# Kernel tuning notes

Measured on AMD Instinct MI355X. Metric: run time of the kernel, lower is better.

The kernel has to match this reference:

```python
import jax, jax.numpy as jnp
from jax import lax

D_MODEL = 1024
BATCH = 16
SEQ = 4096
DEPTH = 4

GRID_W = 64
CTX_LEN = 256
N_MIXERS = 2
N_GLA_LAYERS = (DEPTH + 1) // 2
N_MLA_LAYERS = DEPTH // 2
EPS = 1e-6

GLA_HEADS = 4
GLA_DK = D_MODEL // 2 // GLA_HEADS
GLA_DV = D_MODEL // GLA_HEADS
GLA_GATE_RANK = 16
GLA_GATE_NORMALIZER = 16.0
GLA_CHUNK = 64
GLA_IN = 2 * GLA_HEADS * GLA_DK + 2 * GLA_HEADS * GLA_DV

MLA_HEADS = 8
MLA_NOPE = 128
MLA_ROPE = 64
MLA_QK = MLA_NOPE + MLA_ROPE
MLA_V = 128
MLA_Q_RANK = 384
MLA_KV_RANK = 256
MLA_DOWN = MLA_Q_RANK + MLA_KV_RANK + MLA_ROPE
ROPE_THETA = 10000.0
ROPE_FREQS = MLA_ROPE // 4
Q_BLOCK = 128

D_FF = 2816
CONV_W = 3


def rmsnorm(x, g):
    xf = x.astype(jnp.float32)
    y = xf * lax.rsqrt(jnp.mean(xf * xf, axis=-1, keepdims=True) + EPS)
    return (y * g.astype(jnp.float32)).astype(x.dtype)


def ada_modulation(cond, w, b):
    m = jax.nn.silu(cond) @ w + b
    return jnp.split(m, 6, axis=-1)


def modulate(x, g, shift, scale):
    return rmsnorm(x, g) * (1 + scale[..., None, :]) + shift[..., None, :]


def axial_rope_tables(length):
    rows = length // GRID_W
    t = jnp.arange(rows * GRID_W)
    row = (t // GRID_W).astype(jnp.float32)
    col = (t % GRID_W).astype(jnp.float32)
    inv = ROPE_THETA ** (-jnp.arange(ROPE_FREQS, dtype=jnp.float32) / ROPE_FREQS)
    ang = jnp.stack([row[:, None] * inv, col[:, None] * inv], axis=1)
    return jnp.cos(ang)[:, None], jnp.sin(ang)[:, None]


def apply_axial_rope(x, cos, sin):
    xr = x.astype(jnp.float32).reshape(*x.shape[:-1], 2, 2, ROPE_FREQS)
    x1, x2 = xr[..., 0, :], xr[..., 1, :]
    out = jnp.stack([x1 * cos - x2 * sin, x1 * sin + x2 * cos], axis=-2)
    return out.reshape(x.shape).astype(x.dtype)


def gla_project(h, w_in):
    B, L, _ = h.shape
    q, k, v, r = jnp.split(h @ w_in, [GLA_HEADS * GLA_DK, 2 * GLA_HEADS * GLA_DK,
                                      2 * GLA_HEADS * GLA_DK + GLA_HEADS * GLA_DV], axis=-1)
    q = q.reshape(B, L, GLA_HEADS, GLA_DK) * (GLA_DK ** -0.5)
    k = k.reshape(B, L, GLA_HEADS, GLA_DK)
    v = v.reshape(B, L, GLA_HEADS, GLA_DV)
    return q, k, v, r


def gla_log_decay(h, w1, w2, b):
    z = ((h @ w1) @ w2 + b).astype(jnp.float32)
    return (jax.nn.log_sigmoid(z) / GLA_GATE_NORMALIZER).reshape(*h.shape[:-1], GLA_HEADS, GLA_DK)


def gla_chunked(q, k, v, g, s0):
    B, L, H, _ = q.shape
    n = L // GLA_CHUNK
    def chunks(a):
        return a.reshape(B, n, GLA_CHUNK, H, a.shape[-1]).astype(jnp.float32)
    qc, kc, vc, gc = chunks(q), chunks(k), chunks(v), chunks(g)
    b = jnp.cumsum(gc, axis=2)
    b_last = b[:, :, -1:]
    q_dec = qc * jnp.exp(b)
    k_intra = kc * jnp.exp(-b)
    k_state = kc * jnp.exp(b_last - b)
    mask = jnp.tril(jnp.ones((GLA_CHUNK, GLA_CHUNK), dtype=bool))
    scores = jnp.where(mask, jnp.einsum('bnthd,bnshd->bnhts', q_dec, k_intra), 0.0)
    o_intra = jnp.einsum('bnhts,bnshv->bnthv', scores, vc)

    def step(S, xs):
        qd, ks, vv, bl = xs
        o = jnp.einsum('bthd,bhdv->bthv', qd, S)
        S = S * jnp.exp(bl)[..., None] + jnp.einsum('bthd,bthv->bhdv', ks, vv)
        return S, o

    xs = (jnp.moveaxis(q_dec, 1, 0), jnp.moveaxis(k_state, 1, 0),
          jnp.moveaxis(vc, 1, 0), jnp.moveaxis(b_last[:, :, 0], 1, 0))
    s_final, o_inter = lax.scan(step, s0.astype(jnp.float32), xs)
    o = o_intra + jnp.moveaxis(o_inter, 0, 1)
    return o.reshape(B, L, H, v.shape[-1]).astype(v.dtype), s_final


def gla_bidirectional(q, k, v, g_fwd, g_bwd, s_fwd0, s_bwd0):
    o_f, s_f = gla_chunked(q, k, v, g_fwd, s_fwd0)
    flip = lambda a: jnp.flip(a, axis=1)
    o_b, s_b = gla_chunked(flip(q), flip(k), flip(v), flip(g_bwd), s_bwd0)
    return o_f + flip(o_b), s_f, s_b


def gla_output(o, r, out_norm, w_out):
    B, L = o.shape[:2]
    o = rmsnorm(o, out_norm).reshape(B, L, GLA_HEADS * GLA_DV)
    return (o * jax.nn.silu(r)) @ w_out


def gla_mixer(h, hc, w_in, gate_w1, gate_w2, gate_b, out_norm, w_out, need_ctx_out):
    B = h.shape[0]
    s0 = jnp.zeros((B, GLA_HEADS, GLA_DK, GLA_DV), jnp.float32)
    qc, kc, vc, rc = gla_project(hc, w_in)
    gfc = gla_log_decay(hc, gate_w1[0], gate_w2[0], gate_b[0])
    gbc = gla_log_decay(hc, gate_w1[1], gate_w2[1], gate_b[1])
    oc, s_fwd, s_bwd = gla_bidirectional(qc, kc, vc, gfc, gbc, s0, s0)
    q, k, v, r = gla_project(h, w_in)
    gf = gla_log_decay(h, gate_w1[0], gate_w2[0], gate_b[0])
    gb = gla_log_decay(h, gate_w1[1], gate_w2[1], gate_b[1])
    o, _, _ = gla_bidirectional(q, k, v, gf, gb, s_fwd, s_bwd)
    out = gla_output(o, r, out_norm, w_out)
    out_c = gla_output(oc, rc, out_norm, w_out) if need_ctx_out else None
    return out, out_c


def split_norm(t, g):
    return jnp.concatenate([rmsnorm(t[..., :MLA_NOPE], g[:MLA_NOPE]),
                            rmsnorm(t[..., MLA_NOPE:], g[MLA_NOPE:])], axis=-1)


def mla_qkv(h, w_down, q_lora_norm, kv_lora_norm, w_uq, w_ukv, q_norm, k_norm, rope, want_q):
    B, L, _ = h.shape
    c_q, c_kv, k_pe = jnp.split(h @ w_down, [MLA_Q_RANK, MLA_Q_RANK + MLA_KV_RANK], axis=-1)
    kv = (rmsnorm(c_kv, kv_lora_norm) @ w_ukv).reshape(B, L, MLA_HEADS, MLA_NOPE + MLA_V)
    k_nope, v = kv[..., :MLA_NOPE], kv[..., MLA_NOPE:]
    k_nope = rmsnorm(k_nope, k_norm[:MLA_NOPE])
    k_pe = rmsnorm(k_pe, k_norm[MLA_NOPE:])[:, :, None, :]
    if rope is not None:
        k_pe = apply_axial_rope(k_pe, *rope)
    k = jnp.concatenate([k_nope, jnp.broadcast_to(k_pe, (B, L, MLA_HEADS, MLA_ROPE))], axis=-1)
    q = None
    if want_q:
        q = split_norm((rmsnorm(c_q, q_lora_norm) @ w_uq).reshape(B, L, MLA_HEADS, MLA_QK), q_norm)
        if rope is not None:
            q = jnp.concatenate([q[..., :MLA_NOPE], apply_axial_rope(q[..., MLA_NOPE:], *rope)], axis=-1)
    return q, k, v


def block_softmax_attention(q, k, v):
    B, L, H, Dh = q.shape
    nb = L // Q_BLOCK
    scale = Dh ** -0.5
    qb = jnp.moveaxis(q.reshape(B, nb, Q_BLOCK, H, Dh), 1, 0)
    def one(qblk):
        s = jnp.einsum('bqhd,bkhd->bhqk', qblk, k).astype(jnp.float32) * scale
        p = jax.nn.softmax(s, axis=-1).astype(v.dtype)
        return jnp.einsum('bhqk,bkhv->bqhv', p, v)
    o = lax.map(one, qb)
    return jnp.moveaxis(o, 0, 1).reshape(B, L, H, v.shape[-1])


def mla_mixer(h, hc, w_down, q_lora_norm, kv_lora_norm, w_uq, w_ukv, q_norm, k_norm, w_out, rope, need_ctx_out):
    B, L, _ = h.shape
    qc, kc, vc = mla_qkv(hc, w_down, q_lora_norm, kv_lora_norm, w_uq, w_ukv, q_norm, k_norm, None, need_ctx_out)
    q, k, v = mla_qkv(h, w_down, q_lora_norm, kv_lora_norm, w_uq, w_ukv, q_norm, k_norm, rope, True)
    o = block_softmax_attention(q, jnp.concatenate([kc, k], axis=1), jnp.concatenate([vc, v], axis=1))
    out = o.reshape(B, L, MLA_HEADS * MLA_V) @ w_out
    out_c = None
    if need_ctx_out:
        oc = block_softmax_attention(qc, kc, vc)
        out_c = oc.reshape(B, hc.shape[1], MLA_HEADS * MLA_V) @ w_out
    return out, out_c


def depthwise_conv3(u, w, b):
    up = jnp.pad(u, ((0, 0), (1, 1), (0, 0)))
    return up[:, :-2] * w[0] + up[:, 1:-1] * w[1] + up[:, 2:] * w[2] + b


def conv_ffn(h, w_up, conv_w, conv_b, w_down):
    u = depthwise_conv3(h @ w_up, conv_w, conv_b)
    a, g = jnp.split(u, 2, axis=-1)
    return (jax.nn.silu(g) * a) @ w_down


def setup_inputs(seed: int = 0) -> dict:
    key = jax.random.key(seed)
    ks = jax.random.split(key, 32)
    nrm = lambda k, shape, s: jax.random.normal(k, shape, jnp.float32) * s
    gain = lambda k, shape: 1.0 + 0.05 * jax.random.normal(k, shape, jnp.float32)
    return {
        'x': nrm(ks[0], (BATCH, SEQ, D_MODEL), 1.0),
        'c': nrm(ks[1], (BATCH, D_MODEL), 1.0),
        'ctx': nrm(ks[2], (BATCH, CTX_LEN, D_MODEL), 1.0),
        'c_ctx': nrm(ks[3], (D_MODEL,), 1.0),
        'w_ada': nrm(ks[4], (DEPTH, D_MODEL, 6 * D_MODEL), 0.5 * D_MODEL ** -0.5),
        'b_ada': nrm(ks[5], (DEPTH, 6 * D_MODEL), 0.02),
        'norm_mix': gain(ks[6], (DEPTH, D_MODEL)),
        'norm_ffn': gain(ks[7], (DEPTH, D_MODEL)),
        'gla_w_in': nrm(ks[8], (N_GLA_LAYERS, D_MODEL, GLA_IN), D_MODEL ** -0.5),
        'gla_gate_w1': nrm(ks[9], (N_GLA_LAYERS, 2, D_MODEL, GLA_GATE_RANK), D_MODEL ** -0.5),
        'gla_gate_w2': nrm(ks[10], (N_GLA_LAYERS, 2, GLA_GATE_RANK, GLA_HEADS * GLA_DK), GLA_GATE_RANK ** -0.5),
        'gla_gate_b': nrm(ks[11], (N_GLA_LAYERS, 2, GLA_HEADS * GLA_DK), 0.1),
        'gla_out_norm': gain(ks[12], (N_GLA_LAYERS, GLA_DV)),
        'gla_w_out': nrm(ks[13], (N_GLA_LAYERS, GLA_HEADS * GLA_DV, D_MODEL), (GLA_HEADS * GLA_DV) ** -0.5),
        'mla_w_down': nrm(ks[14], (N_MLA_LAYERS, D_MODEL, MLA_DOWN), D_MODEL ** -0.5),
        'mla_q_lora_norm': gain(ks[15], (N_MLA_LAYERS, MLA_Q_RANK)),
        'mla_kv_lora_norm': gain(ks[16], (N_MLA_LAYERS, MLA_KV_RANK)),
        'mla_w_uq': nrm(ks[17], (N_MLA_LAYERS, MLA_Q_RANK, MLA_HEADS * MLA_QK), MLA_Q_RANK ** -0.5),
        'mla_w_ukv': nrm(ks[18], (N_MLA_LAYERS, MLA_KV_RANK, MLA_HEADS * (MLA_NOPE + MLA_V)), MLA_KV_RANK ** -0.5),
        'mla_q_norm': gain(ks[19], (N_MLA_LAYERS, MLA_QK)),
        'mla_k_norm': gain(ks[20], (N_MLA_LAYERS, MLA_QK)),
        'mla_w_out': nrm(ks[21], (N_MLA_LAYERS, MLA_HEADS * MLA_V, D_MODEL), (MLA_HEADS * MLA_V) ** -0.5),
        'ffn_w_up': nrm(ks[22], (DEPTH, D_MODEL, 2 * D_FF), D_MODEL ** -0.5),
        'ffn_conv_w': nrm(ks[23], (DEPTH, CONV_W, 2 * D_FF), CONV_W ** -0.5),
        'ffn_conv_b': nrm(ks[24], (DEPTH, 2 * D_FF), 0.02),
        'ffn_w_down': nrm(ks[25], (DEPTH, D_FF, D_MODEL), D_FF ** -0.5),
    }


def reference(x, c, ctx, c_ctx, w_ada, b_ada, norm_mix, norm_ffn,
              gla_w_in, gla_gate_w1, gla_gate_w2, gla_gate_b, gla_out_norm, gla_w_out,
              mla_w_down, mla_q_lora_norm, mla_kv_lora_norm, mla_w_uq, mla_w_ukv,
              mla_q_norm, mla_k_norm, mla_w_out,
              ffn_w_up, ffn_conv_w, ffn_conv_b, ffn_w_down):
    rope = axial_rope_tables(x.shape[1])
    xc = ctx
    for i in range(DEPTH):
        last = i == DEPTH - 1
        j = i // N_MIXERS
        sh1, sc1, g1, sh2, sc2, g2 = ada_modulation(c, w_ada[i], b_ada[i])
        csh1, csc1, cg1, csh2, csc2, cg2 = ada_modulation(c_ctx, w_ada[i], b_ada[i])
# ... rest of the reference not shown
```

## Files before the change

### kernel.hip

```cpp
#include <hip/hip_runtime.h>
#include <hip/hip_cooperative_groups.h>
#include <cstdio>
#include <cstdint>
namespace cg = cooperative_groups;

#ifndef MK_MULTI
#define MK_MULTI 0
#endif

#define LAS __attribute__((address_space(3)))
#define DI __device__ __forceinline__
typedef unsigned short bf16_t;
typedef short bf16x8 __attribute__((ext_vector_type(8)));
typedef short s16x4 __attribute__((ext_vector_type(4)));
typedef float f32x2 __attribute__((ext_vector_type(2)));
typedef float f32x4 __attribute__((ext_vector_type(4)));
typedef float f32x16 __attribute__((ext_vector_type(16)));
typedef unsigned u32x2 __attribute__((ext_vector_type(2)));
typedef unsigned u32x4 __attribute__((ext_vector_type(4)));

constexpr int DM = 1024, NB = 16, SEQ = 4096, CTXL = 256;
constexpr int TL = NB * SEQ, TC = NB * CTXL, MR = TL + TC;
constexpr int KEYS = CTXL + SEQ;
constexpr int DFF = 2816, DFFH = 1408;
constexpr int NTHREADS = 512;
constexpr int LDS_BYTES = 131072 + 12288 + 2 * 5120 + 6144;
constexpr int WIMG_F = 3072, PREW_F = 3072 + 2 * 1280;
constexpr int XCH_OFF = 131072;
constexpr int NPH = 43;

constexpr size_t SZ_GIN = 3328ull * 1024 * 2, SZ_SQ = 1024ull * 1024 * 2, SZ_MDOWN = 768ull * 1024 * 2, SZ_MUQ = 1536ull * 384 * 2,
                 SZ_MUKV = 2048ull * 256 * 2, SZ_FUP = 5632ull * 1024 * 2, SZ_FDOWN = 1024ull * 2816 * 2;
constexpr size_t WS_GIN = 0;
constexpr size_t WS_GOUT = WS_GIN + 2 * SZ_GIN;
constexpr size_t WS_MDOWN = WS_GOUT + 2 * SZ_SQ;
constexpr size_t WS_MUQ = WS_MDOWN + 2 * SZ_MDOWN;
constexpr size_t WS_MUKV = WS_MUQ + 2 * SZ_MUQ;
constexpr size_t WS_MOUT = WS_MUKV + 2 * SZ_MUKV;
constexpr size_t WS_FUP = WS_MOUT + 2 * SZ_SQ;
constexpr size_t WS_FDOWN = WS_FUP + 4 * SZ_FUP;
constexpr size_t WS_MOD = WS_FDOWN + 4 * SZ_FDOWN;
constexpr size_t SZ_MOD = 4ull * 17 * 6144 * 4;
constexpr size_t WS_RS = WS_MOD + ((SZ_MOD + 255) / 256) * 256;
constexpr size_t WS_SHW = WS_RS + 2ull * MR * 4;
constexpr size_t WS_XC = WS_SHW + 4ull * 2 * 17 * 5632 * 4;
constexpr size_t WS_H = WS_XC + (size_t)TC * 1024 * 4;
constexpr size_t WS_R = WS_H + (size_t)MR * 1024 * 2;
constexpr size_t WS_QK = WS_R;
constexpr size_t WS_VR = WS_QK + (size_t)MR * 1024 * 2;
constexpr size_t WS_LR = WS_VR + (size_t)MR * 2048 * 2;
constexpr int NCHI = NB * 2 * 4 * 68;
constexpr size_t WS_GQ = WS_LR + (size_t)MR * 32 * 4;
constexpr size_t WS_GK = WS_GQ + (size_t)NCHI * 64 * 128 * 2;
constexpr size_t WS_GP = WS_GK + (size_t)NCHI * 64 * 128 * 2;
constexpr size_t WS_GE = WS_GP + (size_t)NCHI * 64 * 64 * 2;
constexpr size_t WS_GLA_END = WS_GE + (size_t)NCHI * 128 * 4;
constexpr size_t WS_QRAW = WS_R;
constexpr size_t WS_DN = WS_R;
constexpr size_t WS_CQN = WS_QRAW + (size_t)MR * 1536 * 2;
constexpr size_t WS_CKVN = WS_CQN + (size_t)MR * 384 * 2;
constexpr size_t WS_KB = WS_CKVN + (size_t)MR * 256 * 2;
constexpr size_t WS_VB = WS_KB + (size_t)NB * KEYS * 1536 * 2;
constexpr size_t WS_MLA_END = WS_VB + (size_t)NB * KEYS * 1024 * 2;
constexpr size_t WS_ACT = WS_R;
constexpr size_t WS_HALO = WS_ACT + (size_t)MR * 2816 * 2;
constexpr size_t WS_XSA = WS_HALO + 272ull * 22 * 4 * 256 * 4;
constexpr size_t WS_FFN_END = WS_XSA + (size_t)MR * 1024 * 2;
constexpr size_t WS_END = WS_GLA_END > WS_MLA_END ? (WS_GLA_END > WS_FFN_END ? WS_GLA_END : WS_FFN_END) : (WS_MLA_END > WS_FFN_END ? WS_MLA_END : WS_FFN_END);
static_assert(WS_END <= (1ull << 30), "workspace over 1 GiB");

struct Params { const float* in[28]; int ph_lo, ph_hi; };

DI unsigned cvt_pk_bf16(float lo, float hi) { unsigned r; asm("v_cvt_pk_bf16_f32 %0, %1, %2" : "=v"(r) : "v"(lo), "v"(hi)); return r; }
DI float bf_lo(unsigned u) { return __uint_as_float(u << 16); }
DI float bf_hi(unsigned u) { return __uint_as_float(u & 0xffff0000u); }
DI bf16_t f2bf(float f) { return (bf16_t)(cvt_pk_bf16(f, 0.f) & 0xffffu); }
DI float wave_sum(float v) {
#pragma unroll
    for (int o = 32; o >= 1; o >>= 1) v += __shfl_xor(v, o);
    return v;
}
DI float silu_f(float v) { return v * __builtin_amdgcn_rcpf(1.0f + __expf(-v)); }
DI int crow(int r, int hi) { return (r & 3) + 8 * (r >> 2) + 4 * hi; }
DI int tid_opq() { int t = threadIdx.x; asm volatile("" : "+v"(t)); return t; }
DI int opq(int i) { asm volatile("" : "+s"(i)); return i; }

namespace pg8 {
constexpr int BM = 256, BK = 64, HALF = 128, HTB = HALF * BK * 2, STAGE_BYTES = 8 * HTB, NXCD = 8, WGM = 8;
DI int lds_byte(int r, int c) { const int st = (r >> 4) * 2 + (c >> 5), rr = r & 15, cc = c & 31, ob = rr * 64 + cc * 2; return st * 1024 + (ob ^ (((ob >> 9) & 1) << 5)); }
DI void stage_rc(int b, int& R, int& C) { const int st = b / 1024, sb = b % 1024, swz = sb ^ (((sb >> 9) & 1) << 5); R = (st >> 1) * 16 + swz / 64; C = (st & 1) * 32 + (swz % 64) / 2; }
DI int perm32(int rho) { const int n = rho >> 4, i = rho & 15; return 8 * (i >> 2) + 4 * n + (i & 3); }
struct Unit { int pm, pn; };
struct Gemm { const bf16_t* A; const bf16_t* Bt; int M, N, K, lda, ldb; };
struct StaticOrder {
    int nM, nN, nwg, G, c;
    DI void init(int M, int N, int G_, int c_) { nM = M / BM; nN = N / BM; nwg = nM * nN; G = G_; c = c_; }
    DI bool next(int i, Unit& u) const {
        const long L = (long)i * G + c; if (L >= nwg) return false;
        int wgid = (int)L; { const int q = nwg / NXCD, r = nwg % NXCD, xcd = wgid % NXCD, off = wgid / NXCD; wgid = (xcd < r ? xcd * (q + 1) : r * (q + 1) + (xcd - r) * q) + off; }
        const int nig = WGM * nN, gid = wgid / nig, fm = gid * WGM, gsz = (nM - fm) < WGM ? (nM - fm) : WGM;
        u.pm = fm + ((wgid % nig) % gsz); u.pn = (wgid % nig) / gsz; return true;
    }
};

template <class Epi, int KIND>
DI void gemm_phase(LAS unsigned char* lds, const Gemm g, const StaticOrder& S, const Epi& E) {
    constexpr bool perm = Epi::template perm_of<KIND>();
    const int tid = tid_opq(), wid = __builtin_amdgcn_readfirstlane(tid >> 6), lane = tid & 63, wr = wid >> 2, wc = wid & 3, fr = lane & 15, fq = lane >> 4;
    const int K = g.K, nt = K / BK;
    unsigned voffA[2], voffB[2];
#pragma unroll
    for (int i = 0; i < 2; ++i) { int R, C; stage_rc(tid * 16 + i * 8192, R, C); const int Rb = perm ? ((R & ~31) + perm32(R & 31)) : R;
        voffA[i] = (unsigned)(R * g.lda + C) * 2u; voffB[i] = (unsigned)(Rb * g.ldb + C) * 2u; }
    const size_t kstep = (size_t)(BK * 2);
    const size_t hstepA = (size_t)HALF * g.lda * 2, hstepB = (size_t)HALF * g.ldb * 2;
    const size_t tstepA = 2 * hstepA, tstepB = 2 * hstepB;
    const unsigned ldsw = (unsigned)wid * 1024u;
    const int aoff = lds_byte(wr * 64 + fr, fq * 8), boff = lds_byte(wc * 32 + fr, fq * 8);
#define PG8_SA(b, h) (((b) * 2 + (h)) * HTB)
#define PG8_SB(b, h) ((4 + (b) * 2 + (h)) * HTB)
#define PG8_STAGE(bufoff, gbase, voff) do { _Pragma("unroll") for (int _i = 0; _i < 2; ++_i) \
        __builtin_amdgcn_global_load_lds((const unsigned*)((const char*)(gbase) + (voff)[_i]), (LAS unsigned*)(lds + (bufoff) + ldsw + _i * 8192), 16, 0, 0); } while (0)
#define PG8_LDA(dst, b, h) do { _Pragma("unroll") for (int m = 0; m < 4; ++m) _Pragma("unroll") for (int k = 0; k < 2; ++k) dst[m][k] = *(const LAS bf16x8*)(lds + PG8_SA(b, h) + aoff + m * 2048 + k * 1024); } while (0)
#define PG8_LDB(dst, b, h) do { _Pragma("unroll") for (int n = 0; n < 2; ++n) _Pragma("unroll") for (int k = 0; k < 2; ++k) dst[n][k] = *(const LAS bf16x8*)(lds + PG8_SB(b, h) + boff + n * 2048 + k * 1024); } while (0)
#define PG8_MMA(ai, bj, At, Bt) do { __builtin_amdgcn_s_setprio(1); _Pragma("unroll") for (int m = 0; m < 4; ++m) _Pragma("unroll") for (int n = 0; n < 2; ++n) _Pragma("unroll") for (int k = 0; k < 2; ++k) \
        acc[ai][bj][m][n] = __builtin_amdgcn_mfma_f32_16x16x32_bf16(Bt[n][k], At[m][k], acc[ai][bj][m][n], 0, 0, 0); __builtin_amdgcn_s_setprio(0); } while (0)
#define PG8_WAIT_V(n) asm volatile("s_waitcnt vmcnt(" #n ")" ::: "memory")
#define PG8_WAIT_L(n) asm volatile("s_waitcnt lgkmcnt(" #n ")" ::: "memory")
#define PG8_BAR __builtin_amdgcn_s_barrier()
#define PG8_SCHED __builtin_amdgcn_sched_barrier(0)
    Unit cur, nxt; int ui = 0;
    if (!S.next(0, cur)) return;
    f32x4 acc[2][2][4][2];
#pragma unroll
    for (int a = 0; a < 2; ++a)
#pragma unroll
        for (int b = 0; b < 2; ++b)
#pragma unroll
            for (int m = 0; m < 4; ++m)
#pragma unroll
                for (int n = 0; n < 2; ++n) acc[a][b][m][n] = (f32x4){0.f, 0.f, 0.f, 0.f};
    bf16x8 At[4][2], B0[2][2], B1[2][2];
    typename Epi::Pre pre;
    const char* cA = (const char*)g.A + (size_t)cur.pm * tstepA; const char* cB = (const char*)g.Bt + (size_t)cur.pn * tstepB;
    PG8_STAGE(PG8_SB(0, 0), cB, voffB); PG8_STAGE(PG8_SA(0, 0), cA, voffA); PG8_STAGE(PG8_SB(0, 1), cB + hstepB, voffB); PG8_STAGE(PG8_SA(0, 1), cA + hstepA, voffA);
    if (wr == 1) PG8_BAR;
    PG8_WAIT_V(4); PG8_BAR;
    PG8_STAGE(PG8_SB(1, 0), cB + kstep, voffB); PG8_STAGE(PG8_SA(1, 0), cA + kstep, voffA); PG8_STAGE(PG8_SB(1, 1), cB + hstepB + kstep, voffB);
    PG8_WAIT_V(6); PG8_BAR;
    for (;;) {
        const bool has_next = S.next(ui + 1, nxt);
        const char* nA = has_next ? (const char*)g.A + (size_t)nxt.pm * tstepA : cA; const char* nB = has_next ? (const char*)g.Bt + (size_t)nxt.pn * tstepB : cB;
        E.template prefetch<KIND>(pre, cur, wr, wc, fr, fq, ui & 1);
        for (int t = 0; t < nt; t += 2) {
            const bool last = (t == nt - 2);
            const char* a1 = cA + (size_t)(t + 1) * kstep;
            const char* a2 = last ? nA : cA + (size_t)(t + 2) * kstep; const char* b2 = last ? nB : cB + (size_t)(t + 2) * kstep;
            const char* a3 = a2 + kstep; const char* b3 = b2 + kstep;
            PG8_LDB(B0, 0, 0); PG8_SCHED; PG8_LDA(At, 0, 0); PG8_STAGE(PG8_SA(1, 1), a1 + hstepA, voffA);
            PG8_WAIT_L(8); PG8_BAR; PG8_WAIT_L(0); PG8_MMA(0, 0, At, B0); PG8_BAR; PG8_SCHED;
            PG8_LDB(B1, 0, 1); PG8_STAGE(PG8_SB(0, 0), b2, voffB);
            PG8_BAR; PG8_WAIT_L(0); PG8_MMA(0, 1, At, B1); PG8_BAR;
            PG8_LDA(At, 0, 1); PG8_STAGE(PG8_SA(0, 0), a2, voffA);
            PG8_BAR; PG8_WAIT_L(0); PG8_MMA(1, 0, At, B0); PG8_BAR; PG8_SCHED;
            PG8_STAGE(PG8_SB(0, 1), b2 + hstepB, voffB);
            PG8_WAIT_V(6); PG8_BAR; PG8_MMA(1, 1, At, B1); PG8_BAR;
            PG8_LDB(B0, 1, 0); PG8_SCHED; PG8_LDA(At, 1, 0); PG8_STAGE(PG8_SA(0, 1), a2 + hstepA, voffA);
            PG8_WAIT_L(8); PG8_BAR; PG8_WAIT_L(0); PG8_MMA(0, 0, At, B0); PG8_BAR; PG8_SCHED;
            PG8_LDB(B1, 1, 1); PG8_STAGE(PG8_SB(1, 0), b3, voffB);
            PG8_BAR; PG8_WAIT_L(0); PG8_MMA(0, 1, At, B1); PG8_BAR;
            PG8_LDA(At, 1, 1); PG8_STAGE(PG8_SA(1, 0), a3, voffA);
            PG8_BAR; PG8_WAIT_L(0); PG8_MMA(1, 0, At, B0); PG8_BAR; PG8_SCHED;
            PG8_STAGE(PG8_SB(1, 1), b3 + hstepB, voffB);
            PG8_WAIT_V(6); PG8_BAR; PG8_MMA(1, 1, At, B1); PG8_BAR;
        }
        E.template run<KIND>(acc, pre, cur, wr, wc, fr, fq, ui & 1);
        if (!has_next) break;
#pragma unroll
        for (int a = 0; a < 2; ++a)
#pragma unroll
            for (int b = 0; b < 2; ++b)
#pragma unroll
                for (int m = 0; m < 4; ++m)
#pragma unroll
                    for (int n = 0; n < 2; ++n) acc[a][b][m][n] = (f32x4){0.f, 0.f, 0.f, 0.f};
        cur = nxt; cA = nA; cB = nB; ++ui;
    }
    PG8_WAIT_V(0);
    if (wr == 0) PG8_BAR;
    PG8_BAR;
#undef PG8_SA
#undef PG8_SB
#undef PG8_STAGE
#undef PG8_LDA
#undef PG8_LDB
#undef PG8_MMA
#undef PG8_WAIT_V
#undef PG8_WAIT_L
// ... 671 lines not shown
    constexpr float C = SCALE * 1.4426950408889634f;
    float pmax = p0[0];
#pragma unroll
    for (int r = 1; r < 16; ++r) pmax = fmaxf(pmax, p0[r]);
#pragma unroll
    for (int r = 0; r < 16; ++r) pmax = fmaxf(pmax, p1[r]);
    { auto rr = __builtin_amdgcn_permlane32_swap(__float_as_uint(pmax), __float_as_uint(pmax), false, false);
      pmax = fmaxf(__uint_as_float(rr[0]), __uint_as_float(rr[1])); }
    if (__builtin_expect(__all(pmax - m_reg <= THR / SCALE), 1)) { mn = m_reg; alpha = 1.f; }
    else { mn = fmaxf(m_reg, pmax); alpha = __builtin_amdgcn_exp2f((m_reg - mn) * C); m_reg = mn; }
    const float mnC = -mn * C;
#pragma unroll
    for (int r = 0; r < 16; ++r) p0[r] = fmaf(p0[r], C, mnC);
#pragma unroll
    for (int r = 0; r < 16; ++r) p1[r] = fmaf(p1[r], C, mnC);
#pragma unroll
    for (int r = 0; r < 16; ++r) p0[r] = __builtin_amdgcn_exp2f(p0[r]);
}
DI void finishSM(f32x16& p0, f32x16& p1, float alpha, float& l_reg, bf16x8& pa0, bf16x8& pa1, bf16x8& pa2, bf16x8& pa3) {
#pragma unroll
    for (int r = 0; r < 16; ++r) p1[r] = __builtin_amdgcn_exp2f(p1[r]);
    float ps = 0;
#pragma unroll
    for (int r = 0; r < 16; ++r) ps += p0[r];
#pragma unroll
    for (int r = 0; r < 16; ++r) ps += p1[r];
    { auto rr = __builtin_amdgcn_permlane32_swap(__float_as_uint(ps), __float_as_uint(ps), false, false);
      ps = __uint_as_float(rr[0]) + __uint_as_float(rr[1]); }
    l_reg = l_reg * alpha + ps;
#define PK4(P, BASE, OUT) do { unsigned a0 = cvtpk(P[BASE + 0], P[BASE + 1]), a1 = cvtpk(P[BASE + 2], P[BASE + 3]);   \
    unsigned b0 = cvtpk(P[BASE + 4], P[BASE + 5]), b1 = cvtpk(P[BASE + 6], P[BASE + 7]);                              \
    auto r0 = __builtin_amdgcn_permlane32_swap(a0, b0, false, false); auto r1 = __builtin_amdgcn_permlane32_swap(a1, b1, false, false); \
    u32x4 w = {r0[0], r1[0], r0[1], r1[1]}; OUT = *reinterpret_cast<bf16x8*>(&w); } while (0)
    PK4(p0, 0, pa0); PK4(p0, 8, pa1); PK4(p1, 0, pa2); PK4(p1, 8, pa3);
#undef PK4
}
DI void qkt(f32x16& p0, f32x16& p1, const char* Ks, const bf16x8* qr, int r32, int hi) {
#pragma unroll
    for (int r = 0; r < 16; ++r) { p0[r] = 0.f; p1[r] = 0.f; }
#pragma unroll
    for (int d0 = 0; d0 < 12; ++d0) { const int cb = (d0 * 16 + hi * 8) * 2;
        const bf16x8 b0 = *reinterpret_cast<const bf16x8*>(Ks + KSWZ(r32, cb));
        const bf16x8 b1 = *reinterpret_cast<const bf16x8*>(Ks + KSWZ(32 + r32, cb));
        p0 = __builtin_amdgcn_mfma_f32_32x32x16_bf16(b0, qr[d0], p0, 0, 0, 0);
        p1 = __builtin_amdgcn_mfma_f32_32x32x16_bf16(b1, qr[d0], p1, 0, 0, 0); }
}
DI int v_st(int k, int c) { const int kk = (k & ~0xC) | ((k & 4) << 1) | ((k & 8) >> 1); return ((kk >> 3) * 4 + (c >> 5)) * 512 + ((kk & 7) * 32 + (c & 31)) * 2; }
DI int v_rd_base(int lane) { return ((lane & 3) << 3) | (((lane >> 2) & 3) << 6) | (((lane >> 4) & 1) << 5) | (((lane >> 5) & 1) << 8); }
constexpr int v_rd_off(int d0, int ks, int half) { return d0 * 512 + ks * 4096 + half * 2048; }
template <int OFF> DI s16x4 tr_read(int vb) { s16x4 r; asm volatile("ds_read_b64_tr_b16 %0, %1 offset:%2" : "=&v"(r) : "v"(vb), "i"(OFF) : "memory"); return r; }
template <int D0> DI void pv_one(f32x16& od, int vb, bf16x8 pa0, bf16x8 pa1, bf16x8 pa2, bf16x8 pa3) {
    const s16x4 l0 = tr_read<v_rd_off(D0, 0, 0)>(vb), h0 = tr_read<v_rd_off(D0, 0, 1)>(vb), l1 = tr_read<v_rd_off(D0, 1, 0)>(vb), h1 = tr_read<v_rd_off(D0, 1, 1)>(vb);
    const s16x4 l2 = tr_read<v_rd_off(D0, 2, 0)>(vb), h2 = tr_read<v_rd_off(D0, 2, 1)>(vb), l3 = tr_read<v_rd_off(D0, 3, 0)>(vb), h3 = tr_read<v_rd_off(D0, 3, 1)>(vb);
    asm volatile("s_waitcnt lgkmcnt(0)" ::: "memory"); SBAR();
#define PK(L, H) (bf16x8){L[0], L[1], L[2], L[3], H[0], H[1], H[2], H[3]}
    od = __builtin_amdgcn_mfma_f32_32x32x16_bf16(pa0, PK(l0, h0), od, 0, 0, 0);
    od = __builtin_amdgcn_mfma_f32_32x32x16_bf16(pa1, PK(l1, h1), od, 0, 0, 0);
    od = __builtin_amdgcn_mfma_f32_32x32x16_bf16(pa2, PK(l2, h2), od, 0, 0, 0);
    od = __builtin_amdgcn_mfma_f32_32x32x16_bf16(pa3, PK(l3, h3), od, 0, 0, 0);
#undef PK
}
DI void pv_d0(f32x16* o, int vb, bf16x8 pa0, bf16x8 pa1, bf16x8 pa2, bf16x8 pa3) {
    pv_one<0>(o[0], vb, pa0, pa1, pa2, pa3); pv_one<1>(o[1], vb, pa0, pa1, pa2, pa3); pv_one<2>(o[2], vb, pa0, pa1, pa2, pa3); pv_one<3>(o[3], vb, pa0, pa1, pa2, pa3);
}
DI void attn_body(const bf16_t* __restrict__ Qb, const bf16_t* __restrict__ Kh, const bf16_t* __restrict__ Vh, bf16_t* __restrict__ Ob, int seq, char* lds) {
    const int tid = tid_opq(), wid = tid >> 6, lane = tid & 63, r32 = lane & 31, hi = lane >> 5;
    char* V_lds = lds; char* K_lds = lds + 2 * SHM_V;
    float* wsf = (float*)(lds + 2 * SHM_V + 2 * SHM_K) + wid * 64; float* li_l = wsf; float* al_l = wsf + 32;
    float m_reg = -1e30f, l_reg = 0; f32x16 o[4]; bf16x8 qr[12];
#pragma unroll
    for (int d = 0; d < 4; ++d)
#pragma unroll
        for (int r = 0; r < 16; ++r) o[d][r] = 0.f;
    const bf16_t* Qw = Qb + (long)(wid * QBLK + r32) * LDQ + hi * 8;
#pragma unroll
    for (int d0 = 0; d0 < 12; ++d0) qr[d0] = *reinterpret_cast<const bf16x8*>(Qw + d0 * 16);
    const int sr = tid >> 4, sc = (tid & 15) * 8, vst0 = v_st(sr, sc), vst1 = v_st(32 + sr, sc);
    const int pr = tid >> 3, pc = 128 + (tid & 7) * 8;
    const int vb0 = (int)(uintptr_t)V_lds + v_rd_base(lane);
    bf16x8 vs0, vs1, ks0, ks1, kp;
#define SLOAD(k0) do { vs0 = *reinterpret_cast<const bf16x8*>(&Vh[(long)((k0) + sr) * LDV + sc]); vs1 = *reinterpret_cast<const bf16x8*>(&Vh[(long)((k0) + 32 + sr) * LDV + sc]); \
    ks0 = *reinterpret_cast<const bf16x8*>(&Kh[(long)((k0) + sr) * LDK + sc]); ks1 = *reinterpret_cast<const bf16x8*>(&Kh[(long)((k0) + 32 + sr) * LDK + sc]); \
    kp = *reinterpret_cast<const bf16x8*>(&Kh[(long)((k0) + pr) * LDK + pc]); } while (0)
#define SWRITE(b) do { *(bf16x8*)(V_lds + (b) * SHM_V + vst0) = vs0; *(bf16x8*)(V_lds + (b) * SHM_V + vst1) = vs1; \
    *(bf16x8*)(K_lds + (b) * SHM_K + KSWZ(sr, sc * 2)) = ks0; *(bf16x8*)(K_lds + (b) * SHM_K + KSWZ(32 + sr, sc * 2)) = ks1; \
    *(bf16x8*)(K_lds + (b) * SHM_K + KSWZ(pr, pc * 2)) = kp; } while (0)
#define RESC(a) do { if (__any((a) < 1.f)) { if (hi == 0) al_l[r32] = (a); asm volatile("s_waitcnt lgkmcnt(0)" ::: "memory"); \
    _Pragma("unroll") for (int d = 0; d < 4; ++d) _Pragma("unroll") for (int r = 0; r < 16; ++r) o[d][r] *= al_l[crow(r, hi)]; } } while (0)
    f32x16 p0, p1; float mn, al; bf16x8 pa0, pa1, pa2, pa3; const int NT = seq / KVBLK;
    SLOAD(0); asm volatile("s_waitcnt vmcnt(0)" ::: "memory"); SWRITE(0); __syncthreads();
    for (int j = 0; j < NT; ++j) {
        const int cb = j & 1;
        if (j + 1 < NT) SLOAD((j + 1) * KVBLK);
        SBAR(); qkt(p0, p1, K_lds + cb * SHM_K, qr, r32, hi);
        partialSM(p0, p1, m_reg, mn, al);
        finishSM(p0, p1, al, l_reg, pa0, pa1, pa2, pa3);
        RESC(al); SBAR();
        pv_d0(o, vb0 + cb * (int)SHM_V, pa0, pa1, pa2, pa3);
        if (j + 1 < NT) { asm volatile("s_waitcnt vmcnt(0)" ::: "memory"); SWRITE(cb ^ 1); }
        __syncthreads();
    }
    if (hi == 0) li_l[r32] = l_reg; asm volatile("s_waitcnt lgkmcnt(0)" ::: "memory");
    float rli[16];
#pragma unroll
    for (int r = 0; r < 16; ++r) rli[r] = __builtin_amdgcn_rcpf(li_l[crow(r, hi)]);
    bf16_t* Ow = Ob + (long)(wid * QBLK) * LDO;
#pragma unroll
    for (int r = 0; r < 16; ++r) { const int orow = crow(r, hi);
#pragma unroll
        for (int d0 = 0; d0 < 4; ++d0) Ow[(long)orow * LDO + d0 * 32 + r32] = f2bf(o[d0][r] * rli[r]); }
#undef SLOAD
#undef SWRITE
#undef RESC
}
#undef KSWZ
#undef SBAR
}

DI void attn_phase(const bf16_t* Q, const bf16_t* KB, const bf16_t* VB, bf16_t* O, char* lds) {
    for (int it = blockIdx.x; it < 2048 + 128; it += gridDim.x) {
        int b, h, qrow0, seq;
        if (it < 2048) { b = it >> 7; h = (it >> 4) & 7; qrow0 = b * SEQ + (it & 15) * 256; seq = KEYS; }
        else { const int j = it - 2048; b = j >> 3; h = j & 7; qrow0 = TL + b * CTXL; seq = CTXL; }
        att::attn_body(Q + (size_t)qrow0 * 1536 + h * 192, KB + (size_t)b * KEYS * 1536 + h * 192, VB + (size_t)b * KEYS * 1024 + h * 128,
                       O + (size_t)qrow0 * 1024 + h * 128, seq, lds);
        __syncthreads();
    }
}

DI void fixup_phase(const float* halo, const float* cw, const float* cb, bf16_t* act) {
    const int gtid = blockIdx.x * NTHREADS + tid_opq(), gstride = gridDim.x * NTHREADS;
    for (int idx = gtid; idx < 272 * 22 * 64; idx += gstride) {
        const int c4 = (idx & 31) * 4, which = (idx >> 5) & 1, t = idx >> 6, pn = t % 22, pm = t / 22;
        const float* hp = halo + (size_t)(pm * 22 + pn) * 4 * 256;
        const bool sfirst = pm >= 256 || (pm & 15) == 0, slast = pm >= 256 || (pm & 15) == 15;
        const f32x4 z4 = (f32x4){0.f, 0.f, 0.f, 0.f};
        f32x4 pa, pg, ca, cg_, na, ng; int row;
        if (which == 0) { row = pm * 256;
            if (sfirst) { pa = z4; pg = z4; } else { const float* q = halo + (size_t)((pm - 1) * 22 + pn) * 4 * 256 + 3 * 256; pa = *(const f32x4*)(q + c4); pg = *(const f32x4*)(q + 128 + c4); }
            ca = *(const f32x4*)(hp + c4); cg_ = *(const f32x4*)(hp + 128 + c4); na = *(const f32x4*)(hp + 256 + c4); ng = *(const f32x4*)(hp + 256 + 128 + c4);
        } else { row = pm * 256 + 255;
            pa = *(const f32x4*)(hp + 2 * 256 + c4); pg = *(const f32x4*)(hp + 2 * 256 + 128 + c4); ca = *(const f32x4*)(hp + 3 * 256 + c4); cg_ = *(const f32x4*)(hp + 3 * 256 + 128 + c4);
            if (slast) { na = z4; ng = z4; } else { const float* q = halo + (size_t)((pm + 1) * 22 + pn) * 4 * 256; na = *(const f32x4*)(q + c4); ng = *(const f32x4*)(q + 128 + c4); }
        }
        const int ch = pn * 128 + c4;
        const f32x4 w0a = *(const f32x4*)(cw + ch), w1a = *(const f32x4*)(cw + 5632 + ch), w2a = *(const f32x4*)(cw + 2 * 5632 + ch), ba = *(const f32x4*)(cb + ch);
        const f32x4 w0g = *(const f32x4*)(cw + 2816 + ch), w1g = *(const f32x4*)(cw + 5632 + 2816 + ch), w2g = *(const f32x4*)(cw + 2 * 5632 + 2816 + ch), bg = *(const f32x4*)(cb + 2816 + ch);
        const f32x4 av = w0a * pa + w1a * ca + w2a * na + ba, gv = w0g * pg + w1g * cg_ + w2g * ng + bg;
        u32x2 w; w.x = cvt_pk_bf16(silu_f(gv[0]) * av[0], silu_f(gv[1]) * av[1]); w.y = cvt_pk_bf16(silu_f(gv[2]) * av[2], silu_f(gv[3]) * av[3]);
        *(u32x2*)(act + (size_t)row * 2816 + ch) = w;
    }
}

__global__ void __launch_bounds__(NTHREADS) mega(Params p) {
    extern __shared__ __attribute__((aligned(16))) unsigned char smem[];
    LAS unsigned char* lds = (LAS unsigned char*)smem;
    cg::grid_group grid = cg::this_grid();

    for (int ph = p.ph_lo; ph < p.ph_hi; ++ph) {
        unsigned char* ws = (unsigned char*)p.in[opq(27)];
        float* const xout = (float*)p.in[opq(26)];
        float* mod = (float*)(ws + WS_MOD);
        float* xc = (float*)(ws + WS_XC);
        bf16_t* hbuf = (bf16_t*)(ws + WS_H);
        if (ph == 0) {
            prep_phase(p, lds);
#if defined(MK_DUP_OP) && MK_DUP_OP == 99
            grid.sync(); prep_phase(p, lds);
#endif
        } else {
            const int q = ph - 1, lp = q / 21; int r = q % 21; int layer, nmix;
            if (r < 10) { layer = 2 * lp; nmix = 6; } else { layer = 2 * lp + 1; r -= 10; nmix = 7; }
            const bool is_mla = layer & 1; const int j = layer >> 1;
            const float* modl = mod + (size_t)layer * 17 * 6144;
            const bool first = (layer == 0);
            int op = -1, gsel = 0, hf = 0;
            if (r < nmix) {
                if (!is_mla) { op = r == 0 ? 0 : r == 1 ? 2 : r == 2 ? 9 : r == 3 ? 3 : r == 4 ? 4 : 2; gsel = r == 1 ? 0 : 1; }
                else { op = r == 0 ? 0 : r == 1 ? 2 : r == 2 ? 5 : r == 3 ? 2 : r == 4 ? 6 : r == 5 ? 7 : 2; gsel = r == 1 ? 2 : r == 3 ? 3 : 5; }
            } else {
                const int f = r - nmix;
                op = f == 0 ? 1 : f == 2 ? 8 : 2; gsel = f == 1 ? 6 : 7;
            }
            if (op == 1 || (op == 0 && layer > 0)) continue;
#ifdef MK_DUP_OP
            for (int rep_ = 0; rep_ < ((op == MK_DUP_OP || (op == 2 && gsel == MK_DUP_OP - 100)) ? 2 : 1); ++rep_) {
            if (rep_) grid.sync();
#else
            {
#endif
            if (op == 0) {
                norm_phase(p.in[opq(0)], p.in[opq(2)], p.in[opq(6)], modl, 0, 1024, hbuf);
                shw_phase(ws, lds);
            } else if (op == 2) {
                const int ng = (gsel == 3) ? 2 : 1;
                for (int gi = 0; gi < ng; ++gi) {
                    pg8::Gemm g; Epi E; int kind = EPI_BF16;
                    E.ldc = 0; E.xch = (LAS float*)(lds + XCH_OFF); E.q0 = nullptr; E.q1 = nullptr; E.q2 = nullptr; E.q3 = nullptr; E.q4 = nullptr; E.q5 = nullptr;
                    float* const shw_mix = (float*)(ws + WS_SHW) + (size_t)(layer * 2) * 17 * 5632; float* const shw_ffn = shw_mix + 17 * 5632;
                    float* const rs0 = (float*)(ws + WS_RS); float* const rs1 = rs0 + MR;
                    g.M = MR;
                    const int gs = gsel + gi;
                    if (gs == 0) { g.A = hbuf; g.Bt = (const bf16_t*)(ws + WS_GIN + j * SZ_GIN); g.N = 3328; g.K = 1024; g.lda = 1024; g.ldb = 1024;
                        kind = EPI_GLA_IN; E.q0 = ws + WS_QK; E.ldc = 1024; E.q1 = ws + WS_LR; E.q2 = ws + WS_VR; if (!first) { E.q3 = rs1; E.q4 = shw_mix; } }
                    else if (gs == 1 || gs == 5) { g.A = hbuf; g.Bt = (const bf16_t*)(ws + (gs == 1 ? WS_GOUT : WS_MOUT) + j * SZ_SQ); g.N = 1024; g.K = 1024; g.lda = 1024; g.ldb = 1024;
                        kind = EPI_RESID; E.ldc = 0; E.q0 = (void*)(first ? p.in[opq(0)] : xout); E.q1 = (void*)(first ? p.in[opq(2)] : xc); E.q2 = xout; E.q3 = ws; E.q4 = (void*)modl; E.q5 = (void*)(p.in[opq(7)] + layer * 1024);
                        for (int i = blockIdx.x * NTHREADS + tid_opq(); i < MR; i += gridDim.x * NTHREADS) rs1[i] = 0.f; }
                    else if (gs == 2) { g.A = hbuf; g.Bt = (const bf16_t*)(ws + WS_MDOWN + j * SZ_MDOWN); g.N = 768; g.K = 1024; g.lda = 1024; g.ldb = 1024;
                        E.q0 = ws + WS_DN; E.ldc = 768; E.q3 = rs1; E.q4 = shw_mix; }
                    else if (gs == 3) { g.A = (const bf16_t*)(ws + WS_CQN); g.Bt = (const bf16_t*)(ws + WS_MUQ + j * SZ_MUQ); g.N = 1536; g.K = 384; g.lda = 384; g.ldb = 384;
                        E.q0 = ws + WS_QRAW; E.ldc = 1536; }
                    else if (gs == 4) { g.A = (const bf16_t*)(ws + WS_CKVN); g.Bt = (const bf16_t*)(ws + WS_MUKV + j * SZ_MUKV); g.N = 2048; g.K = 256; g.lda = 256; g.ldb = 256;
                        kind = EPI_UKV; E.q0 = ws + WS_KB; E.q1 = ws + WS_VB; }
                    else if (gs == 6) { g.A = (const bf16_t*)(ws + WS_XSA); g.Bt = (const bf16_t*)(ws + WS_FUP + (size_t)layer * SZ_FUP); g.N = 5632; g.K = 1024; g.lda = 1024; g.ldb = 1024;
                        kind = EPI_FFN_UP; E.q0 = ws + WS_ACT; E.ldc = 2816; E.q1 = (void*)(p.in[opq(23)] + (size_t)layer * 3 * 2 * DFF); E.q2 = (void*)(p.in[opq(24)] + (size_t)layer * 2 * DFF);
                        E.q3 = ws + WS_HALO; E.q4 = rs0; E.q5 = shw_ffn; }
                    else { g.A = (const bf16_t*)(ws + WS_ACT); g.Bt = (const bf16_t*)(ws + WS_FDOWN + (size_t)layer * SZ_FDOWN); g.N = 1024; g.K = 2816; g.lda = 2816; g.ldb = 2816;
                        kind = EPI_RESID; E.ldc = 1; E.q0 = xout; E.q1 = xc; E.q2 = xout; E.q3 = ws; E.q4 = (void*)modl; E.q5 = layer < 3 ? (void*)(p.in[opq(6)] + (layer + 1) * 1024) : nullptr;
                        for (int i = blockIdx.x * NTHREADS + tid_opq(); i < MR; i += gridDim.x * NTHREADS) rs0[i] = 0.f; }
                    pg8::StaticOrder S; S.init(g.M, g.N, (int)gridDim.x, (int)blockIdx.x);
                    if (kind == EPI_BF16) pg8::gemm_phase<Epi, EPI_BF16>(lds, g, S, E);
                    else if (kind == EPI_GLA_IN) pg8::gemm_phase<Epi, EPI_GLA_IN>(lds, g, S, E);
                    else if (kind == EPI_RESID) pg8::gemm_phase<Epi, EPI_RESID>(lds, g, S, E);
                    else if (kind == EPI_UKV) pg8::gemm_phase<Epi, EPI_UKV>(lds, g, S, E);
                    else pg8::gemm_phase<Epi, EPI_FFN_UP>(lds, g, S, E);
                    __syncthreads();
                }
            } else if (op == 3) {
                scan_phase((const bf16_t*)(ws + WS_VR), (const bf16_t*)(ws + WS_GQ), (const bf16_t*)(ws + WS_GK), (const bf16_t*)(ws + WS_GP), (const float*)(ws + WS_GE),
                           hbuf, (bf16_t*)(ws + WS_QK), lds);
            } else if (op == 9) {
                gateprep_phase((const bf16_t*)(ws + WS_QK), (const float*)(ws + WS_LR), p.in[opq(10)] + (size_t)j * 2 * 16 * 512, p.in[opq(11)] + (size_t)j * 2 * 512,
                               (bf16_t*)(ws + WS_GQ), (bf16_t*)(ws + WS_GK), (bf16_t*)(ws + WS_GP), (float*)(ws + WS_GE), lds);
            } else if (op == 4) {
                glapost_phase(hbuf, (const bf16_t*)(ws + WS_QK), (const bf16_t*)(ws + WS_VR), p.in[opq(12)] + j * 256, hbuf);
            } else if (op == 5) {
                mlamid_phase((const bf16_t*)(ws + WS_DN), p.in[opq(15)] + j * 384, p.in[opq(16)] + j * 256, p.in[opq(20)] + j * 192, (bf16_t*)(ws + WS_CQN), (bf16_t*)(ws + WS_CKVN), (bf16_t*)(ws + WS_KB));
            } else if (op == 6) {
                qkprep_phase((bf16_t*)(ws + WS_QRAW), (bf16_t*)(ws + WS_KB), p.in[opq(19)] + j * 192, p.in[opq(20)] + j * 192);
            } else if (op == 7) {
                attn_phase((const bf16_t*)(ws + WS_QRAW), (const bf16_t*)(ws + WS_KB), (const bf16_t*)(ws + WS_VB), hbuf, (char*)smem);
            } else if (op == 8) {
                fixup_phase((const float*)(ws + WS_HALO), p.in[opq(23)] + (size_t)layer * 3 * 2 * DFF, p.in[opq(24)] + (size_t)layer * 2 * DFF, (bf16_t*)(ws + WS_ACT));
            }
            }
        }
        if (ph + 1 < p.ph_hi) grid.sync();
    }
}

extern "C" void kernel_launch(void* const* d_in, const int* in_sizes, int n_in, void* d_out, int out_size, void* d_ws, size_t ws_size, hipStream_t stream) {
    static int grid = 0;
    if (grid == 0) {
        if (n_in != 26 || ws_size < WS_END) { fprintf(stderr, "kernel_launch: n_in %d ws %zu (need %zu)\n", n_in, ws_size, (size_t)WS_END); grid = -1; return; }
        int dev = 0, cus = 0, per_cu = 0;
        hipGetDevice(&dev);
        hipDeviceGetAttribute(&cus, hipDeviceAttributeMultiprocessorCount, dev);
        if (hipFuncSetAttribute((const void*)mega, hipFuncAttributeMaxDynamicSharedMemorySize, LDS_BYTES) != hipSuccess) { fprintf(stderr, "kernel_launch: hipFuncSetAttribute failed\n"); grid = -1; return; }
        if (hipOccupancyMaxActiveBlocksPerMultiprocessor(&per_cu, (const void*)mega, NTHREADS, LDS_BYTES) != hipSuccess || per_cu < 1) { fprintf(stderr, "kernel_launch: occupancy query %d\n", per_cu); per_cu = 1; }
        (void)hipGetLastError();
        grid = cus * per_cu;
        fprintf(stderr, "kernel_launch: grid %d (cus %d x %d)\n", grid, cus, per_cu);
    }
    if (grid < 0) return;
    Params p{};
    for (int i = 0; i < 26; ++i) p.in[i] = (const float*)d_in[i];
    p.in[26] = (const float*)d_out; p.in[27] = (const float*)d_ws;
#if MK_MULTI
    for (int ph = 0; ph < NPH; ++ph) {
        p.ph_lo = ph; p.ph_hi = ph + 1;
        hipLaunchKernelGGL(mega, dim3(grid), dim3(NTHREADS), LDS_BYTES, stream, p);
    }
#else
    p.ph_lo = 0; p.ph_hi = NPH;
    void* args[] = {&p};
    hipError_t e = hipLaunchCooperativeKernel((const void*)mega, dim3(grid), dim3(NTHREADS), args, LDS_BYTES, stream);
    if (e != hipSuccess) fprintf(stderr, "cooperative launch failed: %s (grid %d)\n", hipGetErrorString(e), grid);
#endif
}
```

Measured before the change: 14.91 ms.

## Replace cooperative grid.sync with hierarchical per-XCD atomic barrier

Swaps the cooperative-groups grid barrier between phases (after the first) for a custom two-level barrier. Blocks first arrive on a counter for their own XCD, then one representative per XCD meets at a top-level counter, with release and acquire fences at agent scope. The goal is to cut contention and latency across the 42 inter-phase barriers of the persistent kernel. It adds a memset of the barrier region on each launch, a spin timeout escape that could silently break synchronisation, and a dependence on the XCC_ID hardware register read.

```diff
diff --git a/kernel.hip b/kernel.hip
--- a/kernel.hip
+++ b/kernel.hip
@@ -24,7 +24,8 @@
 constexpr int KEYS = CTXL + SEQ;
 constexpr int DFF = 2816, DFFH = 1408;
 constexpr int NTHREADS = 512;
-constexpr int LDS_BYTES = 131072 + 12288 + 2 * 5120 + 6144;
+constexpr int XB_ST_OFF = 131072 + 12288 + 2 * 5120 + 6144;
+constexpr int LDS_BYTES = XB_ST_OFF + 16;
 constexpr int WIMG_F = 3072, PREW_F = 3072 + 2 * 1280;
 constexpr int XCH_OFF = 131072;
 constexpr int NPH = 43;
@@ -43,7 +44,8 @@
 constexpr size_t SZ_MOD = 4ull * 17 * 6144 * 4;
 constexpr size_t WS_RS = WS_MOD + ((SZ_MOD + 255) / 256) * 256;
 constexpr size_t WS_SHW = WS_RS + 2ull * MR * 4;
-constexpr size_t WS_XC = WS_SHW + 4ull * 2 * 17 * 5632 * 4;
+constexpr size_t WS_BAR = WS_SHW + 4ull * 2 * 17 * 5632 * 4;
+constexpr size_t WS_XC = WS_BAR + 16384;
 constexpr size_t WS_H = WS_XC + (size_t)TC * 1024 * 4;
 constexpr size_t WS_R = WS_H + (size_t)MR * 1024 * 2;
 constexpr size_t WS_QK = WS_R;
@@ -1021,10 +1023,76 @@
     }
 }
 
+
+#define XB_TMO      128
+#define XB_XCNT(j)  (256  + 64 * (j))
+#define XB_XSUB(j)  (1280 + 64 * (j))
+#define XB_XGEN(j)  (2304 + 64 * (j))
+#define XB_TOP      3328
+#define XB_TOPGEN   3392
+#define XCD_BAR_WORDS 3456
+#define XB_SPIN_CAP (1u << 18)
+DI unsigned xb_ld(unsigned* p)              { return __hip_atomic_load(p, __ATOMIC_RELAXED, __HIP_MEMORY_SCOPE_AGENT); }
+DI unsigned xb_add(unsigned* p, unsigned v) { return __hip_atomic_fetch_add(p, v, __ATOMIC_RELAXED, __HIP_MEMORY_SCOPE_AGENT); }
+DI unsigned xb_xcc_id() { return (unsigned)__builtin_amdgcn_s_getreg((3 << 11) | 20) & 0xFu; }
+#define XB_SPIN(cond, bar) do { unsigned _sp = 0; while (cond) { __builtin_amdgcn_s_sleep(1); \
+    if ((++_sp & 255u) == 0u) { if (xb_ld(&(bar)[XB_TMO])) break; if (_sp > XB_SPIN_CAP) { atomicAdd(&(bar)[XB_TMO], 1u); break; } } } } while (0)
+struct XcdBarrier { unsigned* bar; unsigned x; volatile LAS unsigned* st; };
+DI XcdBarrier xcd_barrier_post(unsigned* bar, volatile LAS unsigned* st) {
+    XcdBarrier b; b.bar = bar; b.x = xb_xcc_id(); b.st = st;
+    if (threadIdx.x == 0) (void)xb_add(&bar[XB_XCNT(b.x)], 1u);
+    return b;
+}
+DI void xcd_barrier_complete(unsigned* bar, unsigned x, unsigned& nloc, unsigned& nx) {
+    const unsigned G = gridDim.x * gridDim.y * gridDim.z;
+    unsigned sum, cnt, mine, sp = 0u;
+    for (;;) {
+        sum = 0u; cnt = 0u; mine = 0u;
+#pragma unroll
+        for (unsigned j = 0; j < 16; ++j) { const unsigned c = xb_ld(&bar[XB_XCNT(j)]); sum += c; cnt += (c > 0u) ? 1u : 0u; mine = (j == x) ? c : mine; }
+        if (sum == G) break;
+        __builtin_amdgcn_s_sleep(1);
+        if ((++sp & 255u) == 0u) { if (xb_ld(&bar[XB_TMO])) break; if (sp > XB_SPIN_CAP) { atomicAdd(&bar[XB_TMO], 1u); break; } }
+    }
+    nloc = mine > 0u ? mine : 1u; nx = cnt > 0u ? cnt : 1u;
+}
+DI void xcd_barrier(const XcdBarrier& b) {
+    asm volatile("s_waitcnt vmcnt(0)" ::: "memory");
+    __syncthreads();
+    if (threadIdx.x == 0) {
+        unsigned* bar = b.bar;
+        __builtin_amdgcn_s_waitcnt(0);
+        unsigned nloc = b.st[0], nx = b.st[1];
+        if (nloc == 0u) { xcd_barrier_complete(bar, b.x, nloc, nx); b.st[0] = nloc; b.st[1] = nx; }
+        const unsigned old = xb_add(&bar[XB_XSUB(b.x)], 1u);
+        const unsigned gen = old / nloc;
+        if (old + 1u == (gen + 1u) * nloc) {
+            __builtin_amdgcn_fence(__ATOMIC_RELEASE, "agent");
+            asm volatile("s_waitcnt vmcnt(0)" ::: "memory");
+            const unsigned og = xb_add(&bar[XB_TOP], 1u);
+            const unsigned tg = og / nx;
+            if (og + 1u == (tg + 1u) * nx) xb_add(&bar[XB_TOPGEN], 1u);
+            else XB_SPIN(xb_ld(&bar[XB_TOPGEN]) == tg, bar);
+            __builtin_amdgcn_fence(__ATOMIC_ACQUIRE, "agent");
+            xb_add(&bar[XB_XGEN(b.x)], 1u);
+            asm volatile("s_waitcnt vmcnt(0)" ::: "memory");
+        } else {
+            XB_SPIN(xb_ld(&bar[XB_XGEN(b.x)]) == gen, bar);
+            __builtin_amdgcn_fence(__ATOMIC_ACQUIRE, "agent");
+            asm volatile("s_waitcnt vmcnt(0)" ::: "memory");
+        }
+    }
+    __syncthreads();
+}
+
 __global__ void __launch_bounds__(NTHREADS) mega(Params p) {
     extern __shared__ __attribute__((aligned(16))) unsigned char smem[];
     LAS unsigned char* lds = (LAS unsigned char*)smem;
     cg::grid_group grid = cg::this_grid();
+    volatile LAS unsigned* xb_st = (volatile LAS unsigned*)(lds + XB_ST_OFF);
+    if (threadIdx.x < 4) xb_st[threadIdx.x] = 0u;
+    __syncthreads();
+    XcdBarrier xbar = xcd_barrier_post((unsigned*)((unsigned char*)p.in[27] + WS_BAR), xb_st);
 
     for (int ph = p.ph_lo; ph < p.ph_hi; ++ph) {
         unsigned char* ws = (unsigned char*)p.in[opq(27)];
@@ -1114,7 +1182,7 @@
             }
             }
         }
-        if (ph + 1 < p.ph_hi) grid.sync();
+        if (ph + 1 < p.ph_hi) { if (ph == 0) grid.sync(); else xcd_barrier(xbar); }
     }
 }
 
@@ -1135,6 +1203,7 @@
     Params p{};
     for (int i = 0; i < 26; ++i) p.in[i] = (const float*)d_in[i];
     p.in[26] = (const float*)d_out; p.in[27] = (const float*)d_ws;
+    (void)hipMemsetAsync((unsigned char*)d_ws + WS_BAR, 0, 16384, stream);
 #if MK_MULTI
     for (int ph = 0; ph < NPH; ++ph) {
         p.ph_lo = ph; p.ph_hi = ph + 1;
```

Measured after the change: 14.41 ms. 3.4% less time.
